# Optimization experiments

Hardware: AMD Instinct MI355X
Metric: run time of the kernel (lower is better)

The kernel has to match this reference:

```python
import math
import jax
import jax.numpy as jnp
from jax import lax

D_MODEL = 1024
BATCH = 8
SEQ = 2048
DEPTH = 4
DEC_BATCH = 128
DEC_SEQ = 1

N_META = 16
NORM_EPS = 1e-6
CHUNK = 64
CONV_W = 4
N_BRANCH = 3

RW_HEADS = 8
RW_HD = 64
RW_W = RW_HEADS * RW_HD
RW_DECAY_LORA = 64
RW_AAA_LORA = 64
RW_SHIFT_W = 3 * RW_W + RW_DECAY_LORA + RW_AAA_LORA
RW_GN_EPS = 64e-5

SSM_HEADS = 8
SSM_HD = 64
SSM_W = SSM_HEADS * SSM_HD
SSM_STATE = 128
SSM_GROUPS = 2
SSM_CONV_CH = SSM_W + 2 * SSM_GROUPS * SSM_STATE

GDN_HEADS = 4
GDN_HD = 128
GDN_W = GDN_HEADS * GDN_HD
GDN_CONV_CH = 3 * GDN_W

OFF_RW = 0
OFF_RW_Z = OFF_RW + RW_SHIFT_W
OFF_SSM_Z = OFF_RW_Z + RW_W
OFF_SSM_XBC = OFF_SSM_Z + SSM_W
OFF_SSM_DT = OFF_SSM_XBC + SSM_CONV_CH
OFF_GDN_QKV = OFF_SSM_DT + SSM_HEADS
OFF_GDN_Z = OFF_GDN_QKV + GDN_CONV_CH
OFF_GDN_A = OFF_GDN_Z + GDN_W
OFF_GDN_B = OFF_GDN_A + GDN_HEADS
OFF_GATE = OFF_GDN_B + GDN_HEADS
D_IN_PROJ = OFF_GATE + N_BRANCH * D_MODEL

F32 = jnp.float32


def rmsnorm(x, w, eps=NORM_EPS):
    xf = x.astype(F32)
    return xf * lax.rsqrt(jnp.mean(xf * xf, axis=-1, keepdims=True) + eps) * w.astype(F32)


def l2norm(x, eps=1e-6):
    return x * lax.rsqrt(jnp.sum(x * x, axis=-1, keepdims=True) + eps)


def chunk_len(L):
    return CHUNK if L % CHUNK == 0 else L


def causal_conv(u, buf, w):
    L = u.shape[1]
    full = jnp.concatenate([buf.astype(F32), u], axis=1)
    out = full[:, 0:L] * w[0]
    for i in range(1, CONV_W):
        out = out + full[:, i:i + L] * w[i]
    return out, full[:, L:]


def run_segments(fn, seqs, state, split):
    if split:
        y0, state = fn(*[s[:, :split] for s in seqs], state)
        y1, state = fn(*[s[:, split:] for s in seqs], state)
        return jnp.concatenate([y0, y1], axis=1), state
    return fn(*seqs, state)


def wkv7_scan(r, logw, k, v, a, b, s0):
    def step(S, inp):
        r_t, lw_t, k_t, v_t, a_t, b_t = inp
        sa = jnp.einsum('bhvk,bhk->bhv', S, a_t)
        S = (S * jnp.exp(lw_t)[:, :, None, :] + sa[..., None] * b_t[:, :, None, :]
             + v_t[..., None] * k_t[:, :, None, :])
        return S, jnp.einsum('bhvk,bhk->bhv', S, r_t)
    xs = tuple(jnp.moveaxis(t, 1, 0) for t in (r, logw, k, v, a, b))
    S, ys = lax.scan(step, s0, xs)
    return jnp.moveaxis(ys, 0, 1), S


def rwkv7_mix(p_rw, wkv0, prev0, mu, w0, w2, a0, a2, k_k, k_a, r_k, gn_w, gn_b):
    Bsz, L, _ = p_rw.shape
    shifted = jnp.concatenate([prev0.astype(F32)[:, None], p_rw[:, :-1]], axis=1)
    u = p_rw + (shifted - p_rw) * mu
    r = u[..., :RW_W]
    k = u[..., RW_W:2 * RW_W]
    v = u[..., 2 * RW_W:3 * RW_W]
    wd = u[..., 3 * RW_W:3 * RW_W + RW_DECAY_LORA]
    ad = u[..., 3 * RW_W + RW_DECAY_LORA:]
    w = -jax.nn.softplus(-(w0 + jnp.tanh(wd) @ w2)) - 0.5
    log_decay = -jnp.exp(w)
    a = jax.nn.sigmoid(a0 + ad @ a2)
    hs = lambda t: t.reshape(Bsz, L, RW_HEADS, RW_HD)
    kk = l2norm(hs(k * k_k))
    k = k * (1.0 + (a - 1.0) * k_a)
    r, k, v, a, log_decay = (hs(t) for t in (r, k, v, a, log_decay))
    y, wkv1 = wkv7_scan(r, log_decay, k, v, -kk, kk * a, wkv0.astype(F32))
    mean = jnp.mean(y, axis=-1, keepdims=True)
    var = jnp.mean(jnp.square(y - mean), axis=-1, keepdims=True)
    y = ((y - mean) * lax.rsqrt(var + RW_GN_EPS)).reshape(Bsz, L, RW_W) * gn_w + gn_b
    bonus = jnp.sum(r * k * r_k, axis=-1, keepdims=True) * v
    return y + bonus.reshape(Bsz, L, RW_W), wkv1, p_rw[:, -1]


def ssd_chunked(x, dt, a, bm, cm, h0):
    Bsz, L, H, P = x.shape
    R = H // SSM_GROUPS
    c = chunk_len(L)
    n = L // c
    x = x.reshape(Bsz, n, c, SSM_GROUPS, R, P)
    dt = dt.reshape(Bsz, n, c, SSM_GROUPS, R)
    bm = bm.reshape(Bsz, n, c, SSM_GROUPS, SSM_STATE)
    cm = cm.reshape(Bsz, n, c, SSM_GROUPS, SSM_STATE)
    acs = jnp.cumsum(dt * a.reshape(SSM_GROUPS, R), axis=2)
    xdt = x * dt[..., None]
    acs_t = jnp.moveaxis(acs, 2, -1)
    tri = jnp.tril(jnp.ones((c, c), dtype=bool))
    seg = jnp.exp(jnp.where(tri, acs_t[..., :, None] - acs_t[..., None, :], -jnp.inf))
    cb = jnp.einsum('bnigs,bnjgs->bngij', cm, bm)
    y_diag = jnp.einsum('bngrij,bnjgrp->bnigrp', cb[:, :, :, None] * seg, xdt)
    decay_end = jnp.exp(acs[:, :, -1:] - acs)
    st = jnp.einsum('bncgs,bncgr,bncgrp->bngrps', bm, decay_end, xdt)
    tot = jnp.exp(acs[:, :, -1])

    def step(h, inp):
        t, s = inp
        return h * t[..., None, None] + s, h
    hN, h_prev = lax.scan(step, h0.reshape(Bsz, SSM_GROUPS, R, P, SSM_STATE),
                          (jnp.moveaxis(tot, 1, 0), jnp.moveaxis(st, 1, 0)))
    h_prev = jnp.moveaxis(h_prev, 0, 1)
    y_off = jnp.einsum('bnigs,bngrps,bnigr->bnigrp', cm, h_prev, jnp.exp(acs))
    return (y_diag + y_off).reshape(Bsz, L, H, P), hN.reshape(Bsz, H, P, SSM_STATE)


def mamba2_mix(xbc_pre, dt_raw, z, ssm0, conv0, conv_w, conv_b, dt_bias, a_log, d_skip, norm_w, split):
    Bsz, L, _ = xbc_pre.shape
    xbc, conv1 = causal_conv(xbc_pre, conv0, conv_w)
    xbc = jax.nn.silu(xbc + conv_b)
    xs = xbc[..., :SSM_W].reshape(Bsz, L, SSM_HEADS, SSM_HD)
    bm = xbc[..., SSM_W:SSM_W + SSM_GROUPS * SSM_STATE].reshape(Bsz, L, SSM_GROUPS, SSM_STATE)
    cm = xbc[..., SSM_W + SSM_GROUPS * SSM_STATE:].reshape(Bsz, L, SSM_GROUPS, SSM_STATE)
    dt = jax.nn.softplus(dt_raw + dt_bias)
    a = -jnp.exp(a_log.astype(F32))
    y, ssm1 = run_segments(lambda x_, dt_, b_, c_, h_: ssd_chunked(x_, dt_, a, b_, c_, h_),
                           (xs, dt, bm, cm), ssm0.astype(F32), split)
    y = (y + xs * d_skip[:, None]).reshape(Bsz, L, SSM_W)
    g = (y * jax.nn.silu(z)).reshape(Bsz, L, SSM_GROUPS, SSM_W // SSM_GROUPS)
    g = g * lax.rsqrt(jnp.mean(g * g, axis=-1, keepdims=True) + 1e-5)
    return g.reshape(Bsz, L, SSM_W) * norm_w, ssm1, conv1


def gdn_chunked(q, k, v, g, beta, s0):
    Bsz, L, H, D = q.shape
    c = chunk_len(L)
    n = L // c
    blk = lambda t: t.reshape(Bsz, n, c, H, D).transpose(0, 3, 1, 2, 4)
    q, k, v = blk(q), blk(k), blk(v)
    g = g.reshape(Bsz, n, c, H).transpose(0, 3, 1, 2)
    beta = beta.reshape(Bsz, n, c, H).transpose(0, 3, 1, 2)
    gcs = jnp.cumsum(g, axis=-1)
    idx = jnp.arange(c)
    incl = idx[:, None] >= idx[None, :]
    strict = idx[:, None] > idx[None, :]
    decay = jnp.exp(jnp.where(incl, gcs[..., :, None] - gcs[..., None, :], -jnp.inf))
    kb = k * beta[..., None]
    a_mat = jnp.where(strict, jnp.einsum('bhnid,bhnjd->bhnij', kb, k) * decay, 0.0)
    rhs = jnp.concatenate([v * beta[..., None], kb * jnp.exp(gcs)[..., None]], axis=-1)
    sol = lax.linalg.triangular_solve(a_mat, rhs, left_side=True, lower=True, unit_diagonal=True)
    u, w_cum = sol[..., :D], sol[..., D:]
    qk = jnp.where(incl, jnp.einsum('bhnid,bhnjd->bhnij', q, k) * decay, 0.0)
    q_dec = q * jnp.exp(gcs)[..., None]
    k_dec = k * jnp.exp(gcs[..., -1:] - gcs)[..., None]
    g_tot = jnp.exp(gcs[..., -1])

    def step(S, inp):
        u_c, w_c, qd_c, qk_c, kd_c, gt_c = inp
        v_new = u_c - jnp.einsum('bhck,bhkv->bhcv', w_c, S)
        o_c = jnp.einsum('bhck,bhkv->bhcv', qd_c, S) + jnp.einsum('bhij,bhjv->bhiv', qk_c, v_new)
        S = S * gt_c[..., None, None] + jnp.einsum('bhck,bhcv->bhkv', kd_c, v_new)
        return S, o_c
    xs = tuple(jnp.moveaxis(t, 2, 0) for t in (u, w_cum, q_dec, qk, k_dec, g_tot))
    S, o = lax.scan(step, s0, xs)
    return o.transpose(1, 0, 3, 2, 4).reshape(Bsz, L, H, D), S


def gdn_mix(qkv_pre, a_raw, b_raw, z, gdn0, conv0, conv_w, dt_bias, a_log, norm_w, split):
    Bsz, L, _ = qkv_pre.shape
    qkv, conv1 = causal_conv(qkv_pre, conv0, conv_w)
    qkv = jax.nn.silu(qkv)
    hs = lambda t: t.reshape(Bsz, L, GDN_HEADS, GDN_HD)
    q = l2norm(hs(qkv[..., :GDN_W])) * (GDN_HD ** -0.5)
    k = l2norm(hs(qkv[..., GDN_W:2 * GDN_W]))
    v = hs(qkv[..., 2 * GDN_W:])
    g = -jnp.exp(a_log.astype(F32)) * jax.nn.softplus(a_raw + dt_bias)
    beta = jax.nn.sigmoid(b_raw)
    o, gdn1 = run_segments(gdn_chunked, (q, k, v, g, beta), gdn0.astype(F32), split)
    o = o * lax.rsqrt(jnp.mean(o * o, axis=-1, keepdims=True) + 1e-6) * norm_w
    return o.reshape(Bsz, L, GDN_W) * jax.nn.silu(z), gdn1, conv1


def mixer_layer(x, st, p, split):
    wkv0, prev0, ssm0, sconv0, gdn0, gconv0 = st
    Bsz, T, _ = x.shape
    h = rmsnorm(x, p['norm_w'])
    proj = h @ p['w_in']
    rw, wkv1, prev1 = rwkv7_mix(proj[..., OFF_RW:OFF_RW + RW_SHIFT_W], wkv0, prev0, p['rw_mu'],
                                p['rw_w0'], p['rw_w2'], p['rw_a0'], p['rw_a2'], p['rw_k_k'],
                                p['rw_k_a'], p['rw_r_k'], p['rw_gn_w'], p['rw_gn_b'])
    rw = rw * jax.nn.silu(proj[..., OFF_RW_Z:OFF_RW_Z + RW_W])
    sm, ssm1, sconv1 = mamba2_mix(proj[..., OFF_SSM_XBC:OFF_SSM_XBC + SSM_CONV_CH],
                                  proj[..., OFF_SSM_DT:OFF_SSM_DT + SSM_HEADS],
                                  proj[..., OFF_SSM_Z:OFF_SSM_Z + SSM_W], ssm0, sconv0,
                                  p['ssm_conv_w'], p['ssm_conv_b'], p['ssm_dt_bias'],
                                  p['ssm_a_log'], p['ssm_d'], p['ssm_norm_w'], split)
    gd, gdn1, gconv1 = gdn_mix(proj[..., OFF_GDN_QKV:OFF_GDN_QKV + GDN_CONV_CH],
                               proj[..., OFF_GDN_A:OFF_GDN_A + GDN_HEADS],
                               proj[..., OFF_GDN_B:OFF_GDN_B + GDN_HEADS],
                               proj[..., OFF_GDN_Z:OFF_GDN_Z + GDN_W], gdn0, gconv0,
# ... rest of the reference not shown
```

## Files before the change

### kernel.hip

```cpp
#include <hip/hip_runtime.h>
#include <hip/hip_cooperative_groups.h>
#include <cstdio>
namespace cg = cooperative_groups;

#ifndef MULTI_LAUNCH
#define MULTI_LAUNCH 0
#endif

typedef unsigned short bf16_t;
using bf16x8 = __attribute__((ext_vector_type(8))) short;
using f32x4 = __attribute__((ext_vector_type(4))) float;
using u32x4 = __attribute__((ext_vector_type(4))) unsigned;

constexpr int DM = 1024;
constexpr int LP = 2064;
constexpr int NTP = 8 * LP;
constexpr int NT = NTP + 128;
constexpr int DEPTH = 4;
constexpr int DPROJ = 8848;
constexpr int PRE_W = 4352;
constexpr int POST_W = 4608;
constexpr int NPAD = PRE_W + POST_W;
constexpr int PC_RW = 0, PC_XBC = 1664, PC_QKV = 2688, PC_DT = 4224, PC_GA = 4232, PC_GB = 4236;
constexpr int QC_RWZ = 0, QC_SSMZ = 512, QC_GDNZ = 1024, QC_GATE = 1536;

constexpr size_t SZ_X = (size_t)NT * 1024 * 4;
constexpr size_t SZ_PRE = (size_t)NT * PRE_W * 2;
constexpr size_t SZ_POST = (size_t)NT * POST_W * 2;
constexpr size_t OFF_X = 0;
constexpr size_t OFF_PRE = OFF_X + SZ_X;
constexpr size_t OFF_POST = OFF_PRE + SZ_PRE;
constexpr size_t OFF_SCAN = OFF_POST + SZ_POST;
constexpr size_t OFF_RWW = OFF_SCAN;
constexpr size_t OFF_RW5 = OFF_RWW + (size_t)NT * 512 * 4;
constexpr size_t OFF_RWSC = OFF_RW5 + (size_t)NT * 5 * 512 * 2;
constexpr size_t OFF_SXBC = OFF_RWSC + (size_t)NT * 32 * 4;
constexpr size_t OFF_SDT = OFF_SXBC + (size_t)NT * 1024 * 2;
constexpr size_t OFF_GQKV = OFF_SDT + (size_t)NT * 16 * 4;
constexpr size_t OFF_GSC = OFF_GQKV + (size_t)NT * 1536 * 2;
constexpr size_t OFF_STAT = OFF_GSC + (size_t)NT * 16 * 4;
constexpr size_t OFF_WIN = OFF_STAT + (size_t)NT * 32 * 4;
constexpr size_t OFF_WBR = OFF_WIN + (size_t)NPAD * 1024 * 2;
constexpr size_t OFF_WOUT = OFF_WBR + (size_t)3 * 1024 * 512 * 2;
constexpr size_t OFF_W2T = OFF_WOUT + (size_t)1024 * 1024 * 2;
constexpr size_t OFF_A2T = OFF_W2T + (size_t)512 * 64 * 2;
constexpr size_t OFF_BAR = OFF_A2T + (size_t)512 * 64 * 2;
constexpr size_t BAR_BYTES = 3456 * 4;
constexpr size_t WS_NEED = OFF_BAR + 16384;
constexpr size_t OFF_H = OFF_SCAN;
constexpr size_t OFF_BR = OFF_PRE;
constexpr size_t OFF_MERGED = OFF_PRE + (size_t)NT * 1536 * 2;

constexpr size_t O_YP = 0;
constexpr size_t O_YS = O_YP + (size_t)8 * 2048 * 1024;
constexpr size_t O_P_WKV = O_YS + (size_t)128 * 1024;
constexpr size_t O_P_SHIFT = O_P_WKV + (size_t)4 * 8 * 8 * 64 * 64;
constexpr size_t O_P_SSM = O_P_SHIFT + (size_t)4 * 8 * 1664;
constexpr size_t O_P_SCONV = O_P_SSM + (size_t)4 * 8 * 8 * 64 * 128;
constexpr size_t O_P_GDN = O_P_SCONV + (size_t)4 * 8 * 3 * 1024;
constexpr size_t O_P_GCONV = O_P_GDN + (size_t)4 * 8 * 4 * 128 * 128;
constexpr size_t O_S_WKV = O_P_GCONV + (size_t)4 * 8 * 3 * 1536;
constexpr size_t O_S_SHIFT = O_S_WKV + (size_t)4 * 128 * 8 * 64 * 64;
constexpr size_t O_S_SSM = O_S_SHIFT + (size_t)4 * 128 * 1664;
constexpr size_t O_S_SCONV = O_S_SSM + (size_t)4 * 128 * 8 * 64 * 128;
constexpr size_t O_S_GDN = O_S_SCONV + (size_t)4 * 128 * 3 * 1024;
constexpr size_t O_S_GCONV = O_S_GDN + (size_t)4 * 128 * 4 * 128 * 128;
constexpr size_t O_TOTAL = O_S_GCONV + (size_t)4 * 128 * 3 * 1536;

constexpr int SMEM_BYTES = 73728;
constexpr int LDS_STRIDE = 64;

struct Params {
  const float* in[36];
  float* out;
  char* ws;
};

__device__ __forceinline__ bf16_t f2bf(float f) {
  unsigned u = __float_as_uint(f);
  u += 0x7fffu + ((u >> 16) & 1u);
  return (bf16_t)(u >> 16);
}
__device__ __forceinline__ float bf2f(bf16_t h) { return __uint_as_float(((unsigned)h) << 16); }
// ... 261 lines not shown
      ss = wave_sum(ss);
      const float rs = rsqrtf(ss * (1.f / 1024.f) + 1e-6f);
      const float4* nw = (const float4*)(p.in[9] + (size_t)l * 1024);
#pragma unroll
      for (int i = 0; i < 4; ++i) {
        if (l == 0) ((float4*)(X + (size_t)row * 1024))[lane + 64 * i] = v[i];
        const float4 w = nw[lane + 64 * i];
        uint2 o;
        o.x = pack2(v[i].x * rs * w.x, v[i].y * rs * w.y);
        o.y = pack2(v[i].z * rs * w.z, v[i].w * rs * w.w);
        *(uint2*)(H + (size_t)row * 1024 + (lane + 64 * i) * 4) = o;
      }
    } else {
      int t = it - n_row_items;
      if (t < n_in) {
        if (l == 0) {
          const int nt = t >> 4, kt = t & 15;
          convert_tile<true>(p.in[10] + (size_t)l * 1024 * DPROJ, DPROJ, nt * 64, kt * 64,
                             (bf16_t*)(p.ws + OFF_WIN), 1024, smem);
        }
      } else if (t < n_in + n_br) {
        t -= n_in;
        const int b = t / 128, r = t - b * 128;
        const int nt = r >> 3, kt = r & 7;
        convert_tile<false>(p.in[31 + b] + (size_t)l * 512 * 1024, 1024, nt * 64, kt * 64,
                            (bf16_t*)(p.ws + OFF_WBR) + (size_t)b * 1024 * 512, 512, smem);
      } else if (t < n_in + n_br + n_out) {
        t -= n_in + n_br;
        const int nt = t >> 4, kt = t & 15;
        convert_tile<false>(p.in[34] + (size_t)l * 1024 * 1024, 1024, nt * 64, kt * 64,
                            (bf16_t*)(p.ws + OFF_WOUT), 1024, smem);
      } else {
        t -= n_in + n_br + n_out;
        if (l == 0) {
          const int which = t >> 3, nt = t & 7;
          convert_tile<false>(p.in[which ? 15 : 13] + (size_t)l * 64 * 512, 512, nt * 64, 0,
                              (bf16_t*)(p.ws + (which ? OFF_A2T : OFF_W2T)), 64, smem);
        }
      }
    }
  }
}

__device__ __forceinline__ void phase_gemm_in(const Params& p, char* smem) {
  const bf16_t* H = (const bf16_t*)(p.ws + OFF_H);
  const bf16_t* W = (const bf16_t*)(p.ws + OFF_WIN);
  bf16_t* PRE = (bf16_t*)(p.ws + OFF_PRE);
  bf16_t* POST = (bf16_t*)(p.ws + OFF_POST);
  const int tid_ = otid(); const int lane = tid_ & 63, wave = tid_ >> 6, wm = wave >> 1, wn = wave & 1;
  const int MT = NT / 256, NTn = NPAD / 128;
  const int iters = tile_iters(MT, NTn);
  for (int it = 0; it < iters; ++it) {
    int mt, nt;
    if (!tile_at(it, MT, NTn, mt, nt)) break;
    f32x4 acc[8][4];
#pragma unroll
    for (int i = 0; i < 8; ++i)
#pragma unroll
      for (int j = 0; j < 4; ++j) acc[i][j] = (f32x4){0.f, 0.f, 0.f, 0.f};
    gemm_core_big(H + (size_t)mt * 256 * 1024, 1024, W + (size_t)nt * 128 * 1024, 1024, 1024, acc, smem);
    bf16_t* dst; int ldd, ncol0;
    if (nt < PRE_W / 128) { dst = PRE; ldd = PRE_W; ncol0 = nt * 128; }
    else { dst = POST; ldd = POST_W; ncol0 = (nt - PRE_W / 128) * 128; }
#pragma unroll
    for (int i = 0; i < 8; ++i) {
      const int m = mt * 256 + wm * 128 + i * 16 + (lane & 15);
#pragma unroll
// ... 344 lines not shown
    const float nega = -__expf(p.in[29][l * 4 + wave]);
    const float dtb = p.in[28][l * 4 + wave];
#pragma unroll
    for (int k = 0; k < 8; ++k) {
      float val[3][2];
#pragma unroll
      for (int i = 0; i < 3; ++i) {
        const float a0 = bflo(x[i][k]) * w[i][0].x + bflo(x[i][k + 1]) * w[i][1].x + bflo(x[i][k + 2]) * w[i][2].x + bflo(x[i][k + 3]) * w[i][3].x;
        const float a1 = bfhi(x[i][k]) * w[i][0].y + bfhi(x[i][k + 1]) * w[i][1].y + bfhi(x[i][k + 2]) * w[i][2].y + bfhi(x[i][k + 3]) * w[i][3].y;
        val[i][0] = siluf_(a0); val[i][1] = siluf_(a1);
      }
      const int row = row0 + k;
      const float ssq = wave_sum(val[0][0] * val[0][0] + val[0][1] * val[0][1]);
      const float ssk = wave_sum(val[1][0] * val[1][0] + val[1][1] * val[1][1]);
      const float rq = rsqrtf(ssq + 1e-6f) * 0.08838834764831845f;
      const float rk = rsqrtf(ssk + 1e-6f);
      const unsigned uq = pack2(val[0][0] * rq, val[0][1] * rq);
      const unsigned uk = pack2(val[1][0] * rk, val[1][1] * rk);
      const unsigned uv = pack2(val[2][0], val[2][1]);
      const float qk = wave_sum(bflo(uq) * bflo(uk) + bfhi(uq) * bfhi(uk));
      *(unsigned*)(GQKV + (size_t)row * 1536 + 2 * tid) = uq;
      *(unsigned*)(GQKV + (size_t)row * 1536 + 512 + 2 * tid) = uk;
      *(unsigned*)(GQKV + (size_t)row * 1536 + 1024 + 2 * tid) = uv;
      if (lane == 0) {
        const int h = wave;
        const float g = nega * softplusf_(bf2f(PRE[(size_t)row * PRE_W + PC_GA + h]) + dtb);
        *(float4*)(GSC + ((size_t)row * 4 + h) * 4) =
            make_float4(__expf(g), sigmoidf_(bf2f(PRE[(size_t)row * PRE_W + PC_GB + h])), qk, 0.f);
      }
    }
  }
}

__device__ __forceinline__ void phase_prep(const Params& p, int l, char* smem) {
  const int ng = NT / 16;
  const int nc = NT / 8;
  for (int it = blockIdx.x; it < ng + nc; it += gridDim.x) {
    if (it < ng) prep_rwkv(p, l, it, smem); else prep_conv(p, l, it - ng);
  }
}

using f32x2 = __attribute__((ext_vector_type(2))) float;
__device__ __forceinline__ f32x2 lo2(const f32x4& v) { return __builtin_shufflevector(v, v, 0, 1); }
__device__ __forceinline__ f32x2 hi2(const f32x4& v) { return __builtin_shufflevector(v, v, 2, 3); }
__device__ __forceinline__ f32x2 splat2(float x) { return (f32x2){x, x}; }

__device__ __forceinline__ void cvt8(const u32x4& u, float4& lo, float4& hi) {
  lo = make_float4(bflo(u.x), bfhi(u.x), bflo(u.y), bfhi(u.y));
  hi = make_float4(bflo(u.z), bfhi(u.z), bflo(u.w), bfhi(u.w));
}

#define SCAN_INTERLEAVE(nds, nvalu)                                   \
  _Pragma("unroll") for (int i_ = 0; i_ < (nds); ++i_) {               \
    __builtin_amdgcn_sched_group_barrier(0x100, 1, 0);                 \
    __builtin_amdgcn_sched_group_barrier(0x002, (nvalu), 0);           \
  }
struct RwP { f32x4 pw; u32x4 pb[3]; float4 psc; uint2 zn; };
struct SsP { u32x4 pb[3]; float2 psc; uint2 zn; };
struct GdP { u32x4 pb[3]; float4 psc; unsigned zn; };
struct RwRegs { f32x4 a[2], wr[2], w[2], b[2], k[2]; f32x4 sc; f32x2 v; };
__device__ __forceinline__ void rw_load(RwRegs& R, const float* vb, const float* sb, int t, int k0, int vrow0) {
  const float* vt = vb + t * 384 + k0;
#pragma unroll
  for (int q = 0; q < 2; ++q) {
    R.a[q] = *(const f32x4*)(vt + q * 4);
    R.wr[q] = *(const f32x4*)(vt + 128 + q * 4);
    R.w[q] = *(const f32x4*)(vt + 64 + q * 4);
    R.b[q] = *(const f32x4*)(vt + 192 + q * 4);
    R.k[q] = *(const f32x4*)(vt + 256 + q * 4);
  }
  R.v = *(const f32x2*)(vb + t * 384 + 320 + vrow0);
  R.sc = *(const f32x4*)(sb + t * 4);
}
__device__ __forceinline__ f32x2 rw_step(f32x2 (&S)[2][4], const RwRegs& R) {
  float sa[2], sy[2];
#pragma unroll
  for (int r = 0; r < 2; ++r) {
    f32x2 a0 = S[r][0] * lo2(R.a[0]);
    f32x2 a1 = S[r][1] * hi2(R.a[0]);
    f32x2 y0 = S[r][0] * lo2(R.wr[0]);
    f32x2 y1 = S[r][1] * hi2(R.wr[0]);
    a0 += S[r][2] * lo2(R.a[1]);
    a1 += S[r][3] * hi2(R.a[1]);
    y0 += S[r][2] * lo2(R.wr[1]);
    y1 += S[r][3] * hi2(R.wr[1]);
    a0 += a1; y0 += y1;
    sa[r] = a0.x + a0.y; sy[r] = y0.x + y0.y;
  }
  sa[0] = red8(sa[0]); sa[1] = red8(sa[1]); sy[0] = red8(sy[0]); sy[1] = red8(sy[1]);
  f32x2 yv;
#pragma unroll
  for (int r = 0; r < 2; ++r) {
    const float vr = r ? R.v.y : R.v.x;
    const f32x2 sa2 = splat2(sa[r]), vv2 = splat2(vr);
    S[r][0] = S[r][0] * lo2(R.w[0]) + (sa2 * lo2(R.b[0]) + vv2 * lo2(R.k[0]));
    S[r][1] = S[r][1] * hi2(R.w[0]) + (sa2 * hi2(R.b[0]) + vv2 * hi2(R.k[0]));
    S[r][2] = S[r][2] * lo2(R.w[1]) + (sa2 * lo2(R.b[1]) + vv2 * lo2(R.k[1]));
    S[r][3] = S[r][3] * hi2(R.w[1]) + (sa2 * hi2(R.b[1]) + vv2 * hi2(R.k[1]));
    const float y = sy[r] + sa[r] * R.sc.x + vr * R.sc.y;
    if (r) yv.y = y; else yv.x = y;
  }
  return yv;
}

__device__ __forceinline__ void scan_rwkv(const Params& p, int l, int seq, int h, char* smem) {
  float* vec = (float*)smem;
  float* scb = vec + 2 * 16 * 384;
  float* yb = scb + 2 * 16 * 4;
  const int tid = otid(), lane = tid & 63, wave = tid >> 6;
  const int vrow0 = wave * 16 + (lane >> 3) * 2, part = lane & 7, k0 = part * 8;
  int T, row0; const float* st_in; float* st_out;
  if (seq < 8) { T = LP; row0 = seq * LP; st_in = nullptr; st_out = p.out + O_P_WKV + (((size_t)l * 8 + seq) * 8 + h) * 4096; }
  else { const int b = seq - 8; T = 1; row0 = NTP + b;
         st_in = p.in[2] + (((size_t)l * 128 + b) * 8 + h) * 4096;
         st_out = p.out + O_S_WKV + (((size_t)l * 128 + b) * 8 + h) * 4096; }
  f32x2 S[2][4];
  if (st_in) {
#pragma unroll
    for (int r = 0; r < 2; ++r)
#pragma unroll
      for (int q = 0; q < 2; ++q) {
        const f32x4 v = *(const f32x4*)(st_in + (vrow0 + r) * 64 + k0 + q * 4);
        S[r][2 * q] = lo2(v); S[r][2 * q + 1] = hi2(v);
      }
  } else {
#pragma unroll
    for (int r = 0; r < 2; ++r)
#pragma unroll
      for (int i = 0; i < 4; ++i) S[r][i] = splat2(0.f);
  }
  const float* RWW = (const float*)(p.ws + OFF_RWW);
  const bf16_t* RW5 = (const bf16_t*)(p.ws + OFF_RW5);
  const float* RWSC = (const float*)(p.ws + OFF_RWSC);
  const bf16_t* POST = (const bf16_t*)(p.ws + OFF_POST);
  bf16_t* BR = (bf16_t*)(p.out + O_YP);
  const int st_t = tid >> 4, st_j = tid & 15;
  const float4 gw = *(const float4*)(p.in[19] + (size_t)l * 512 + h * 64 + st_j * 4);
  const float4 gb = *(const float4*)(p.in[20] + (size_t)l * 512 + h * 64 + st_j * 4);
// ... 18 lines not shown
    P.zn = *(const uint2*)(POST + oZ + cc * POST_W);
    P.pb[0] = *(const u32x4*)(RW5 + oB[0] + cc * 2560);
    P.pb[1] = *(const u32x4*)(RW5 + oB[1] + cc * 2560);
    if (tid < 128) P.pb[2] = *(const u32x4*)(RW5 + oB[2] + cc * 2560);
    if (tid < 16) P.psc = *(const float4*)(RWSC + oS + cc * 32);
  };
  int sB_[3];
#pragma unroll
  for (int i = 0; i < 3; ++i) {
    const int idx = (tid + 256 * i < 640) ? tid + 256 * i : 0;
    const int arr = idx >> 7, rem = idx & 127, tt = rem >> 3, chn = rem & 7;
    sB_[i] = tt * 384 + ((arr == 0) ? 0 : arr + 1) * 64 + chn * 8;
  }
  const int sW_ = st_t * 384 + 64 + st_j * 4;
  auto stage = [&](const RwP& P, int buf)
  {
    float* vb_ = vec + buf * 16 * 384;
    *(f32x4*)(vb_ + sW_) = P.pw;
    float4 lo, hi;
    cvt8(P.pb[0], lo, hi); *(float4*)(vb_ + sB_[0]) = lo; *(float4*)(vb_ + sB_[0] + 4) = hi;
    cvt8(P.pb[1], lo, hi); *(float4*)(vb_ + sB_[1]) = lo; *(float4*)(vb_ + sB_[1] + 4) = hi;
    if (tid < 128) { cvt8(P.pb[2], lo, hi); *(float4*)(vb_ + sB_[2]) = lo; *(float4*)(vb_ + sB_[2] + 4) = hi; }
    if (tid < 16) *(float4*)(scb + buf * 64 + tid * 4) = P.psc;
  };
  RwP P0{}, P1{};
  __syncthreads();
  prefetch(P0, 0);
  stage(P0, 0);
  zc = P0.zn;
  if (nch > 1) prefetch(P1, 1);
  __syncthreads();
  auto body = [&](int c, RwP& Pfree, const RwP& Pfull) {
    const int cur = c & 1;
    prefetch(Pfree, min(c + 2, nch - 1));
    const int nsteps = min(16, T - c * 16);
    const float* vb = vec + cur * 16 * 384;
    const float* sb = scb + cur * 64;
    RwRegs RA, RB;
    float* ydummy = yb + 16 * 64 + tid * 2;
    rw_load(RA, vb, sb, 0, k0, vrow0);
    for (int t = 0; t < nsteps; t += 2) {
      rw_load(RB, vb, sb, min(t + 1, 15), k0, vrow0);
      const f32x2 y0v = rw_step(S, RA);
      *(f32x2*)((part == 0) ? (yb + t * 64 + vrow0) : ydummy) = y0v;
      SCAN_INTERLEAVE(13, 4);
      if (t + 1 < nsteps) {
        rw_load(RA, vb, sb, min(t + 2, 15), k0, vrow0);
        const f32x2 y1v = rw_step(S, RB);
        *(f32x2*)((part == 0) ? (yb + (t + 1) * 64 + vrow0) : ydummy) = y1v;
        SCAN_INTERLEAVE(13, 4);
      }
    }
    __syncthreads();
    {
      const int t = st_t, c4 = st_j * 4;
      const bool valid = t < nsteps;
      const float4 y = *(const float4*)(yb + t * 64 + c4);
      float s = red16(y.x + y.y + y.z + y.w);
      const float mean = s * (1.f / 64.f);
      const float d0 = y.x - mean, d1 = y.y - mean, d2 = y.z - mean, d3 = y.w - mean;
      const float var = red16(d0 * d0 + d1 * d1 + d2 * d2 + d3 * d3) * (1.f / 64.f);
      const float rstd = rsqrtf(var + 64e-5f);
      if (valid) {
        const int row = row0 + c * 16 + t;
        const float rks = sb[t * 4 + 2];
        const float4 v4 = *(const float4*)(vb + t * 384 + 320 + c4);
// ... 22 lines not shown

struct SsRegs { f32x4 B[4], C[4]; f32x2 sc; f32x2 x; };
__device__ __forceinline__ void ss_load(SsRegs& R, const float* vb, const float* sb, int t, int n0, int prow0) {
  const float* vt = vb + t * 320;
#pragma unroll
  for (int q = 0; q < 4; ++q) {
    R.B[q] = *(const f32x4*)(vt + n0 + q * 4);
    R.C[q] = *(const f32x4*)(vt + 128 + n0 + q * 4);
  }
  R.x = *(const f32x2*)(vt + 256 + prow0);
  R.sc = *(const f32x2*)(sb + t * 2);
}
__device__ __forceinline__ f32x2 ss_step(f32x2 (&S)[2][8], const SsRegs& R) {
  const f32x2 dA2 = splat2(R.sc.y);
  f32x2 out;
#pragma unroll
  for (int r = 0; r < 2; ++r) {
    const f32x2 xdt2 = splat2((r ? R.x.y : R.x.x) * R.sc.x);
    f32x2 y0 = splat2(0.f), y1 = splat2(0.f);
#pragma unroll
    for (int q = 0; q < 4; ++q) {
      S[r][2 * q] = S[r][2 * q] * dA2 + xdt2 * lo2(R.B[q]);
      S[r][2 * q + 1] = S[r][2 * q + 1] * dA2 + xdt2 * hi2(R.B[q]);
      y0 += S[r][2 * q] * lo2(R.C[q]);
      y1 += S[r][2 * q + 1] * hi2(R.C[q]);
    }
    y0 += y1;
    const float y = red8(y0.x + y0.y);
    if (r) out.y = y; else out.x = y;
  }
  return out;
}

__device__ __forceinline__ void scan_ssm(const Params& p, int l, int seq, int h, char* smem) {
  float* vec = (float*)smem;
  float* scb = vec + 2 * 16 * 320;
  float* yb = scb + 2 * 16 * 2;
  const int tid = otid(), lane = tid & 63, wave = tid >> 6;
  const int prow0 = wave * 16 + (lane >> 3) * 2, part = lane & 7, n0 = part * 16;
  const int g = h >> 2;
  int T, row0; const float* st_in; float* st_out;
  if (seq < 8) { T = LP; row0 = seq * LP; st_in = nullptr; st_out = p.out + O_P_SSM + (((size_t)l * 8 + seq) * 8 + h) * 8192; }
  else { const int b = seq - 8; T = 1; row0 = NTP + b;
         st_in = p.in[4] + (((size_t)l * 128 + b) * 8 + h) * 8192;
         st_out = p.out + O_S_SSM + (((size_t)l * 128 + b) * 8 + h) * 8192; }
  f32x2 S[2][8];
  if (st_in) {
#pragma unroll
    for (int r = 0; r < 2; ++r)
#pragma unroll
      for (int q = 0; q < 4; ++q) {
        const f32x4 v = *(const f32x4*)(st_in + (prow0 + r) * 128 + n0 + q * 4);
        S[r][2 * q] = lo2(v); S[r][2 * q + 1] = hi2(v);
      }
  } else {
#pragma unroll
    for (int r = 0; r < 2; ++r)
#pragma unroll
      for (int i = 0; i < 8; ++i) S[r][i] = splat2(0.f);
  }
  const bf16_t* SXBC = (const bf16_t*)(p.ws + OFF_SXBC);
  const float* SDT = (const float*)(p.ws + OFF_SDT);
  const bf16_t* POST = (const bf16_t*)(p.ws + OFF_POST);
  bf16_t* BR = (bf16_t*)(p.out + O_YP);
  float* STAT = (float*)(p.ws + OFF_STAT);
  const float dskip = p.in[25][l * 8 + h];
  const int nch = (T + 15) >> 4;
// ... 18 lines not shown
  {
    const int cc = c * 16;
    P.pb[0] = *(const u32x4*)(SXBC + oB[0] + cc * 1024);
    P.pb[1] = *(const u32x4*)(SXBC + oB[1] + cc * 1024);
    if (tid < 128) P.pb[2] = *(const u32x4*)(SXBC + oB[2] + cc * 1024);
    P.zn = *(const uint2*)(POST + oZ + cc * POST_W);
    if (tid < 16) P.psc = *(const float2*)(SDT + oS + cc * 16);
  };
  int sB_[3];
#pragma unroll
  for (int i = 0; i < 3; ++i) {
    const int idx = (tid + 256 * i < 640) ? tid + 256 * i : 0;
    const int tt = idx / 40, chn = idx - tt * 40;
    sB_[i] = tt * 320 + chn * 8;
  }
  auto stage = [&](const SsP& P, int buf)
  {
    float* vb_ = vec + buf * 16 * 320;
    float4 lo, hi;
    cvt8(P.pb[0], lo, hi); *(float4*)(vb_ + sB_[0]) = lo; *(float4*)(vb_ + sB_[0] + 4) = hi;
    cvt8(P.pb[1], lo, hi); *(float4*)(vb_ + sB_[1]) = lo; *(float4*)(vb_ + sB_[1] + 4) = hi;
    if (tid < 128) { cvt8(P.pb[2], lo, hi); *(float4*)(vb_ + sB_[2]) = lo; *(float4*)(vb_ + sB_[2] + 4) = hi; }
    if (tid < 16) *(float2*)(scb + buf * 32 + tid * 2) = P.psc;
  };
  SsP P0{}, P1{};
  __syncthreads();
  prefetch(P0, 0);
  stage(P0, 0);
  zc = P0.zn;
  if (nch > 1) prefetch(P1, 1);
  __syncthreads();
  auto body = [&](int c, SsP& Pfree, const SsP& Pfull) {
    const int cur = c & 1;
    prefetch(Pfree, min(c + 2, nch - 1));
    const int nsteps = min(16, T - c * 16);
    const float* vb = vec + cur * 16 * 320;
    const float* sb = scb + cur * 32;
    SsRegs RA, RB;
    float* ydummy = yb + 16 * 64 + tid * 2;
    ss_load(RA, vb, sb, 0, n0, prow0);
    for (int t = 0; t < nsteps; t += 2) {
      ss_load(RB, vb, sb, min(t + 1, 15), n0, prow0);
      const f32x2 y0v = ss_step(S, RA);
      *(f32x2*)((part == 0) ? (yb + t * 64 + prow0) : ydummy) = y0v;
      SCAN_INTERLEAVE(10, 5);
      if (t + 1 < nsteps) {
        ss_load(RA, vb, sb, min(t + 2, 15), n0, prow0);
        const f32x2 y1v = ss_step(S, RB);
        *(f32x2*)((part == 0) ? (yb + (t + 1) * 64 + prow0) : ydummy) = y1v;
        SCAN_INTERLEAVE(10, 5);
      }
    }
    __syncthreads();
    {
      const int t = st_t, c4 = st_j * 4;
      const bool valid = t < nsteps;
      const int row = row0 + c * 16 + (valid ? t : 0);
      const float4 y = *(const float4*)(yb + t * 64 + c4);
      const float4 x = *(const float4*)(vb + t * 320 + 256 + c4);
      const float g0 = (y.x + dskip * x.x) * siluf_(bflo(zc.x));
      const float g1 = (y.y + dskip * x.y) * siluf_(bfhi(zc.x));
      const float g2 = (y.z + dskip * x.z) * siluf_(bflo(zc.y));
      const float g3 = (y.w + dskip * x.w) * siluf_(bfhi(zc.y));
      const float ssq = red16(g0 * g0 + g1 * g1 + g2 * g2 + g3 * g3);
      if (valid) {
        uint2 o; o.x = pack2(g0, g1); o.y = pack2(g2, g3);
// ... 19 lines not shown
struct GdRegs { f32x4 q[4], k[4]; f32x4 sc; float v; };
__device__ __forceinline__ void gd_load(GdRegs& R, const float* vb, const float* sb, int t, int k0, int cl) {
  const float* vt = vb + t * 288;
#pragma unroll
  for (int q = 0; q < 4; ++q) {
    R.q[q] = *(const f32x4*)(vt + k0 + q * 4);
    R.k[q] = *(const f32x4*)(vt + 128 + k0 + q * 4);
  }
  R.v = vt[256 + cl];
  R.sc = *(const f32x4*)(sb + t * 4);
}
__device__ __forceinline__ float gd_step(f32x2 (&S)[8], const GdRegs& R) {
  f32x2 k0a = splat2(0.f), k1a = splat2(0.f), q0a = splat2(0.f), q1a = splat2(0.f);
#pragma unroll
  for (int q = 0; q < 4; ++q) {
    k0a += S[2 * q] * lo2(R.k[q]);
    k1a += S[2 * q + 1] * hi2(R.k[q]);
    q0a += S[2 * q] * lo2(R.q[q]);
    q1a += S[2 * q + 1] * hi2(R.q[q]);
  }
  k0a += k1a; q0a += q1a;
  const float dK = red8(k0a.x + k0a.y), dQ = red8(q0a.x + q0a.y);
  const float vn = R.sc.y * (R.v - R.sc.x * dK);
  const float o = R.sc.x * dQ + R.sc.z * vn;
  const f32x2 al2 = splat2(R.sc.x), vn2 = splat2(vn);
#pragma unroll
  for (int q = 0; q < 4; ++q) {
    S[2 * q] = S[2 * q] * al2 + lo2(R.k[q]) * vn2;
    S[2 * q + 1] = S[2 * q + 1] * al2 + hi2(R.k[q]) * vn2;
  }
  return o;
}

__device__ __forceinline__ void scan_gdn(const Params& p, int l, int seq, int h, int qt, char* smem) {
  float* vec = (float*)smem;
  float* scb = vec + 2 * 16 * 288;
  float* yb = scb + 2 * 16 * 4;
  const int tid = otid(), lane = tid & 63, wave = tid >> 6;
  const int cl = wave * 8 + (lane >> 3), part = lane & 7, k0 = part * 16;
  const int col = qt * 32 + cl;
  int T, row0; const float* st_in; float* st_out;
  if (seq < 8) { T = LP; row0 = seq * LP; st_in = nullptr; st_out = p.out + O_P_GDN + (((size_t)l * 8 + seq) * 4 + h) * 16384; }
  else { const int b = seq - 8; T = 1; row0 = NTP + b;
         st_in = p.in[6] + (((size_t)l * 128 + b) * 4 + h) * 16384;
         st_out = p.out + O_S_GDN + (((size_t)l * 128 + b) * 4 + h) * 16384; }
  f32x2 S[8];
  if (st_in) {
#pragma unroll
    for (int i = 0; i < 8; ++i) {
      S[i].x = st_in[(size_t)(k0 + 2 * i) * 128 + col];
      S[i].y = st_in[(size_t)(k0 + 2 * i + 1) * 128 + col];
    }
  } else {
#pragma unroll
    for (int i = 0; i < 8; ++i) S[i] = splat2(0.f);
  }
  const bf16_t* GQKV = (const bf16_t*)(p.ws + OFF_GQKV);
  const float* GSC = (const float*)(p.ws + OFF_GSC);
  const bf16_t* POST = (const bf16_t*)(p.ws + OFF_POST);
  bf16_t* BR = (bf16_t*)(p.out + O_YP);
  float* STAT = (float*)(p.ws + OFF_STAT);
  const int nch = (T + 15) >> 4;
  unsigned zc = 0;
  const int st_t = tid >> 4, st_j = tid & 15;

  const int tcl = (T >= 16) ? 1 : 0;
  const int oZ = (row0 + st_t * tcl) * POST_W + QC_GDNZ + h * 128 + qt * 32 + st_j * 2;
// ... 13 lines not shown
  {
    const int cc = c * 16;
    P.pb[0] = *(const u32x4*)(GQKV + oB[0] + cc * 1536);
    P.pb[1] = *(const u32x4*)(GQKV + oB[1] + cc * 1536);
    if (tid < 64) P.pb[2] = *(const u32x4*)(GQKV + oB[2] + cc * 1536);
    P.zn = *(const unsigned*)(POST + oZ + cc * POST_W);
    if (tid < 16) P.psc = *(const float4*)(GSC + oS + cc * 16);
  };
  int sB_[3];
#pragma unroll
  for (int i = 0; i < 3; ++i) {
    const int idx = (tid + 256 * i < 576) ? tid + 256 * i : 0;
    const int tt = idx / 36, chn = idx - tt * 36;
    sB_[i] = tt * 288 + chn * 8;
  }
  auto stage = [&](const GdP& P, int buf)
  {
    float* vb_ = vec + buf * 16 * 288;
    float4 lo, hi;
    cvt8(P.pb[0], lo, hi); *(float4*)(vb_ + sB_[0]) = lo; *(float4*)(vb_ + sB_[0] + 4) = hi;
    cvt8(P.pb[1], lo, hi); *(float4*)(vb_ + sB_[1]) = lo; *(float4*)(vb_ + sB_[1] + 4) = hi;
    if (tid < 64) { cvt8(P.pb[2], lo, hi); *(float4*)(vb_ + sB_[2]) = lo; *(float4*)(vb_ + sB_[2] + 4) = hi; }
    if (tid < 16) *(float4*)(scb + buf * 64 + tid * 4) = P.psc;
  };
  GdP P0{}, P1{};
  __syncthreads();
  prefetch(P0, 0);
  stage(P0, 0);
  zc = P0.zn;
  if (nch > 1) prefetch(P1, 1);
  __syncthreads();
  auto body = [&](int c, GdP& Pfree, const GdP& Pfull) {
    const int cur = c & 1;
    prefetch(Pfree, min(c + 2, nch - 1));
    const int nsteps = min(16, T - c * 16);
    const float* vb = vec + cur * 16 * 288;
    const float* sb = scb + cur * 64;
    GdRegs RA, RB;
    float* ydummy = yb + 16 * 32 + tid;
    gd_load(RA, vb, sb, 0, k0, cl);
    for (int t = 0; t < nsteps; t += 2) {
      gd_load(RB, vb, sb, min(t + 1, 15), k0, cl);
      const float o0v = gd_step(S, RA);
      *((part == 0) ? (yb + t * 32 + cl) : ydummy) = o0v;
      SCAN_INTERLEAVE(10, 4);
      if (t + 1 < nsteps) {
        gd_load(RA, vb, sb, min(t + 2, 15), k0, cl);
        const float o1v = gd_step(S, RB);
        *((part == 0) ? (yb + (t + 1) * 32 + cl) : ydummy) = o1v;
        SCAN_INTERLEAVE(10, 4);
      }
    }
    __syncthreads();
    {
      const int t = st_t, c2 = st_j * 2;
      const bool valid = t < nsteps;
      const int row = row0 + c * 16 + (valid ? t : 0);
      const float2 o = *(const float2*)(yb + t * 32 + c2);
      const float ssq = red16(o.x * o.x + o.y * o.y);
      if (valid) {
        *(unsigned*)(BR + (size_t)row * 1536 + 1024 + h * 128 + qt * 32 + c2) =
            pack2(o.x * siluf_(bflo(zc)), o.y * siluf_(bfhi(zc)));
        if (st_j == 0) STAT[(size_t)row * 32 + 16 + h * 4 + qt] = ssq;
      }
    }
    if (c + 1 < nch) { stage(Pfull, cur ^ 1); zc = Pfull.zn; }
    __syncthreads();
  };
  for (int c = 0; c < nch; c += 2) {
    body(c, P0, P1);
    if (c + 1 < nch) body(c + 1, P1, P0);
  }
#pragma unroll
  for (int i = 0; i < 8; ++i) {
    st_out[(size_t)(k0 + 2 * i) * 128 + col] = S[i].x;
    st_out[(size_t)(k0 + 2 * i + 1) * 128 + col] = S[i].y;
  }
}

__device__ __forceinline__ void scan_item(const Params& p, int l, int idx, bool is_long, char* smem) {
  const int ns = is_long ? 8 : 128;
  const int sbase = is_long ? 0 : 8;
  const int n_rw = ns * 8, n_ss = ns * 8;
  if (idx < n_rw) { scan_rwkv(p, l, sbase + idx / 8, idx % 8, smem); return; }
  idx -= n_rw;
  if (idx < n_ss) { scan_ssm(p, l, sbase + idx / 8, idx % 8, smem); return; }
  idx -= n_ss;
  { const int s = idx / 16, r = idx % 16; scan_gdn(p, l, sbase + s, r >> 2, r & 3, smem); }
}

__device__ __forceinline__ void phase_scan(const Params& p, int l, char* smem) {
  const int G = gridDim.x, bid = blockIdx.x;
  const int nlong = 256, nshort = 4096;
  int v0, stride, limit;
  if (G >= nlong + 64) {
    if (bid < nlong) { v0 = bid; stride = G; limit = nlong; }
    else { v0 = bid; stride = G - nlong; limit = nlong + nshort; }
  } else { v0 = bid; stride = G; limit = nlong + nshort; }
  for (int v = v0; v < limit; v += stride) {
    const bool is_long = v < nlong;
    scan_item(p, l, is_long ? v : v - nlong, is_long, smem);
  }
  if (l + 1 < DEPTH) {
    const int n_in = (NPAD / 64) * 16, n_lora = 16;
    int w0, wstride;
    if (G >= nlong + 64) { w0 = (bid >= nlong) ? bid - nlong : n_in + n_lora; wstride = G - nlong; }
    else { w0 = bid; wstride = G; }
    __syncthreads();
    for (int t = w0; t < n_in + n_lora; t += wstride) {
      if (t < n_in) {
        const int nt = t >> 4, kt = t & 15;
        convert_tile<true>(p.in[10] + (size_t)(l + 1) * 1024 * DPROJ, DPROJ, nt * 64, kt * 64,
                           (bf16_t*)(p.ws + OFF_WIN), 1024, smem);
      } else {
        const int u = t - n_in;
        const int which = u >> 3, nt = u & 7;
        convert_tile<false>(p.in[which ? 15 : 13] + (size_t)(l + 1) * 64 * 512, 512, nt * 64, 0,
                            (bf16_t*)(p.ws + (which ? OFF_A2T : OFF_W2T)), 64, smem);
      }
    }
  }
}

__device__ __forceinline__ void phase_post(const Params& p, int l) {
  const int tid = otid(), lane = tid & 63, wave = tid >> 6;
  bf16_t* BR = (bf16_t*)(p.out + O_YP);
  const float* STAT = (const float*)(p.ws + OFF_STAT);
  const float* snw = p.in[26] + (size_t)l * 512;
  const float* gnw = p.in[30] + (size_t)l * 128;
  for (int it = blockIdx.x; it < NT / 4; it += gridDim.x) {
    const int row = it * 4 + wave;
    float rs; const float* nw;
    if (lane < 32) {
      const int g = lane >> 4;
      const float4 a = *(const float4*)(STAT + (size_t)row * 32 + g * 4);
      const float s = (a.x + a.y) + (a.z + a.w);
      rs = rsqrtf(s * (1.f / 256.f) + 1e-5f);
      nw = snw + lane * 16;
    } else {
      const int hh = (lane - 32) >> 3;
      const float4 a = *(const float4*)(STAT + (size_t)row * 32 + 16 + hh * 4);
      const float s = (a.x + a.y) + (a.z + a.w);
      rs = rsqrtf(s * (1.f / 128.f) + 1e-6f);
      nw = gnw + ((lane - 32) & 7) * 16;
    }
    bf16_t* ptr = BR + (size_t)row * 1536 + 512 + lane * 16;
#pragma unroll
    for (int q = 0; q < 2; ++q) {
      uint4 u = *(const uint4*)(ptr + q * 8);
      const float4 w0 = *(const float4*)(nw + q * 8);
      const float4 w1 = *(const float4*)(nw + q * 8 + 4);
      u.x = pack2(bflo(u.x) * rs * w0.x, bfhi(u.x) * rs * w0.y);
      u.y = pack2(bflo(u.y) * rs * w0.z, bfhi(u.y) * rs * w0.w);
// ... 183 lines not shown
            XB_SPIN(xb_ld(&bar[XB_XGEN(b.x)]) == gen, bar);
            __builtin_amdgcn_fence(__ATOMIC_ACQUIRE, "agent");
            asm volatile("s_waitcnt vmcnt(0)" ::: "memory");
        }
    }
    __syncthreads();
}


constexpr int PH_PER_LAYER = 7;
constexpr int N_PHASES = DEPTH * PH_PER_LAYER + 1;

__global__ void __launch_bounds__(256, 2) mega_kernel(Params p, int ph_begin, int ph_end) {
  __shared__ __attribute__((aligned(16))) char smem[SMEM_BYTES];
  __shared__ uint4 xb_words;
  if (threadIdx.x == 0) xb_words = make_uint4(0u, 0u, 0u, 0u);
  __syncthreads();
  const XcdBarrier xb = xcd_barrier_post((unsigned*)(p.ws + OFF_BAR), (volatile LAS unsigned*)&xb_words);
  for (int ph = ph_begin; ph < ph_end; ++ph) {
    if (ph == N_PHASES - 1) {
      phase_final(p);
    } else {
      const int l = ph / PH_PER_LAYER, k = ph - l * PH_PER_LAYER;
#ifdef DOUBLE_MASK
      const int nrep = ((DOUBLE_MASK >> k) & 1) ? 2 : 1;
      for (int rep = 0; rep < nrep; ++rep)
#endif
#ifndef PHMASK
#define PHMASK 0x7f
#endif
      switch (k) {
        case 0: if (PHMASK & 1) phase_norm_convert(p, l, smem); break;
        case 1: if (PHMASK & 2) phase_gemm_in(p, smem); break;
        case 2: if (PHMASK & 4) phase_prep(p, l, smem); break;
        case 3: if (PHMASK & 8) phase_scan(p, l, smem); break;
        case 4: if (PHMASK & 16) phase_post(p, l); break;
        case 5: if (PHMASK & 32) phase_gemm_merge(p, smem); break;
        default: if (PHMASK & 64) phase_gemm_out(p, smem); break;
      }
    }
    if (ph + 1 < ph_end) {
      if (ph == ph_begin) cg::this_grid().sync();
      else xcd_barrier(xb);
    }
  }
}

extern "C" void kernel_launch(void* const* d_in, const int* in_sizes, int n_in, void* d_out, int out_size, void* d_ws,
                              size_t ws_size, hipStream_t stream) {
  if (n_in < 36 || ws_size < WS_NEED || (size_t)out_size < O_TOTAL) {
    fprintf(stderr, "kernel_launch: unexpected sizes n_in=%d ws=%zu need=%zu out=%d\n", n_in, ws_size, WS_NEED, out_size);
    return;
  }
  static int grid_blocks = 0;
  if (!grid_blocks) {
    int dev = 0, cus = 0, per_cu = 0;
    hipGetDevice(&dev);
    hipDeviceGetAttribute(&cus, hipDeviceAttributeMultiprocessorCount, dev);
    hipOccupancyMaxActiveBlocksPerMultiprocessor(&per_cu, mega_kernel, 256, 0);
    if (per_cu > 2) per_cu = 2;
    if (per_cu < 1) per_cu = 1;
    grid_blocks = cus * per_cu;
  }
  Params p{};
  for (int i = 0; i < 36; ++i) p.in[i] = (const float*)d_in[i];
  p.out = (float*)d_out;
  p.ws = (char*)d_ws;
  (void)hipMemsetAsync((char*)d_ws + OFF_BAR, 0, BAR_BYTES, stream);
#if MULTI_LAUNCH
  for (int ph = 0; ph < N_PHASES; ++ph) {
    hipLaunchKernelGGL(mega_kernel, dim3(grid_blocks), dim3(256), 0, stream, p, ph, ph + 1);
  }
#else
  int b = 0, e = N_PHASES;
  void* args[] = {&p, &b, &e};
  hipError_t err = hipLaunchCooperativeKernel((void*)mega_kernel, dim3(grid_blocks), dim3(256), args, 0, stream);
  if (err != hipSuccess) fprintf(stderr, "cooperative launch failed: %s (grid %d)\n", hipGetErrorString(err), grid_blocks);
#endif
}
```

Measured before the change: 6.354 ms.

## Overlap conv prep of later sequence slabs with long-sequence scans via flags

Before, the prep phase finished completely before the scan phase began. Now conv prep for the long prompt sequences is split into three slabs. Only the first slab runs in the prep phase. The spare blocks then produce slabs 2 and 3 during the scan phase and publish per-slab completion flags, while the long-sequence SSM and GDN scans spin-wait on those flags just before prefetching chunks that need them. The aim is to hide prep work behind the long serial scans and cut the idle time of the non-long blocks. As a side effect, the LoRA weight transposes move into the layer's norm/convert phase. This adds flag polling, release/acquire fences, and a bounded-spin timeout that could silently proceed on stale data.

```diff
diff --git a/kernel.hip b/kernel.hip
--- a/kernel.hip
+++ b/kernel.hip
@@ -46,9 +46,9 @@
 constexpr size_t OFF_A2T = OFF_W2T + (size_t)512 * 64 * 2;
 constexpr size_t OFF_BAR = OFF_A2T + (size_t)512 * 64 * 2;
 constexpr size_t BAR_BYTES = 3456 * 4;
-constexpr size_t WS_NEED = OFF_BAR + 16384;
+constexpr size_t OFF_FLAGS = OFF_BAR + 16384;
+constexpr size_t WS_NEED = OFF_FLAGS + 1024;
 constexpr size_t OFF_H = OFF_SCAN;
-constexpr size_t OFF_BR = OFF_PRE;
 constexpr size_t OFF_MERGED = OFF_PRE + (size_t)NT * 1536 * 2;
 
 constexpr size_t O_YP = 0;
@@ -376,7 +376,7 @@
                             (bf16_t*)(p.ws + OFF_WOUT), 1024, smem);
       } else {
         t -= n_in + n_br + n_out;
-        if (l == 0) {
+        {
           const int which = t >> 3, nt = t & 7;
           convert_tile<false>(p.in[which ? 15 : 13] + (size_t)l * 64 * 512, 512, nt * 64, 0,
                               (bf16_t*)(p.ws + (which ? OFF_A2T : OFF_W2T)), 64, smem);
@@ -787,13 +787,28 @@
   }
 }
 
-__device__ __forceinline__ void phase_prep(const Params& p, int l, char* smem) {
-  const int ng = NT / 16;
-  const int nc = NT / 8;
-  for (int it = blockIdx.x; it < ng + nc; it += gridDim.x) {
-    if (it < ng) prep_rwkv(p, l, it, smem); else prep_conv(p, l, it - ng);
-  }
-}
+
+__device__ __forceinline__ unsigned ho_ld(const unsigned* p) { return __hip_atomic_load(p, __ATOMIC_RELAXED, __HIP_MEMORY_SCOPE_AGENT); }
+__device__ __forceinline__ void slab_publish(unsigned* flag) {
+  asm volatile("s_waitcnt vmcnt(0)" ::: "memory");
+  __syncthreads();
+  if (threadIdx.x == 0) {
+    __builtin_amdgcn_fence(__ATOMIC_RELEASE, "agent");
+    asm volatile("s_waitcnt vmcnt(0)" ::: "memory");
+    (void)__hip_atomic_fetch_add(flag, 1u, __ATOMIC_RELAXED, __HIP_MEMORY_SCOPE_AGENT);
+  }
+}
+__device__ __forceinline__ void slab_wait(const unsigned* flag, unsigned expect) {
+  if (threadIdx.x == 0) {
+    unsigned sp = 0;
+    while (ho_ld(flag) < expect) { __builtin_amdgcn_s_sleep(2); if (++sp > (1u << 20)) break; }
+    __builtin_amdgcn_fence(__ATOMIC_ACQUIRE, "agent");
+    asm volatile("s_waitcnt vmcnt(0)" ::: "memory");
+  }
+  __syncthreads();
+}
+constexpr int SLAB_CHUNKS = 43;
+constexpr int SLAB_GUARD = 8;
 
 using f32x2 = __attribute__((ext_vector_type(2))) float;
 __device__ __forceinline__ f32x2 lo2(const f32x4& v) { return __builtin_shufflevector(v, v, 0, 1); }
@@ -858,7 +873,7 @@
   return yv;
 }
 
-__device__ __forceinline__ void scan_rwkv(const Params& p, int l, int seq, int h, char* smem) {
+__device__ __forceinline__ void scan_rwkv(const Params& p, int l, int seq, int h, char* smem, const unsigned* wflags, unsigned wexpect) {
   float* vec = (float*)smem;
   float* scb = vec + 2 * 16 * 384;
   float* yb = scb + 2 * 16 * 4;
@@ -943,6 +958,8 @@
   __syncthreads();
   auto body = [&](int c, RwP& Pfree, const RwP& Pfull) {
     const int cur = c & 1;
+    if (wexpect && T > 16 && (c + 2 == SLAB_CHUNKS - SLAB_GUARD || c + 2 == 2 * SLAB_CHUNKS - SLAB_GUARD))
+      slab_wait(wflags + ((c + 2 == SLAB_CHUNKS - SLAB_GUARD) ? 0 : 16), wexpect);
     prefetch(Pfree, min(c + 2, nch - 1));
     const int nsteps = min(16, T - c * 16);
     const float* vb = vec + cur * 16 * 384;
@@ -1031,7 +1048,7 @@
   return out;
 }
 
-__device__ __forceinline__ void scan_ssm(const Params& p, int l, int seq, int h, char* smem) {
+__device__ __forceinline__ void scan_ssm(const Params& p, int l, int seq, int h, char* smem, const unsigned* wflags, unsigned wexpect) {
   float* vec = (float*)smem;
   float* scb = vec + 2 * 16 * 320;
   float* yb = scb + 2 * 16 * 2;
@@ -1116,6 +1133,8 @@
   __syncthreads();
   auto body = [&](int c, SsP& Pfree, const SsP& Pfull) {
     const int cur = c & 1;
+    if (wexpect && T > 16 && (c + 2 == SLAB_CHUNKS - SLAB_GUARD || c + 2 == 2 * SLAB_CHUNKS - SLAB_GUARD))
+      slab_wait(wflags + ((c + 2 == SLAB_CHUNKS - SLAB_GUARD) ? 0 : 16), wexpect);
     prefetch(Pfree, min(c + 2, nch - 1));
     const int nsteps = min(16, T - c * 16);
     const float* vb = vec + cur * 16 * 320;
@@ -1201,7 +1220,7 @@
   return o;
 }
 
-__device__ __forceinline__ void scan_gdn(const Params& p, int l, int seq, int h, int qt, char* smem) {
+__device__ __forceinline__ void scan_gdn(const Params& p, int l, int seq, int h, int qt, char* smem, const unsigned* wflags, unsigned wexpect) {
   float* vec = (float*)smem;
   float* scb = vec + 2 * 16 * 288;
   float* yb = scb + 2 * 16 * 4;
@@ -1281,6 +1300,8 @@
   __syncthreads();
   auto body = [&](int c, GdP& Pfree, const GdP& Pfull) {
     const int cur = c & 1;
+    if (wexpect && T > 16 && (c + 2 == SLAB_CHUNKS - SLAB_GUARD || c + 2 == 2 * SLAB_CHUNKS - SLAB_GUARD))
+      slab_wait(wflags + ((c + 2 == SLAB_CHUNKS - SLAB_GUARD) ? 0 : 16), wexpect);
     prefetch(Pfree, min(c + 2, nch - 1));
     const int nsteps = min(16, T - c * 16);
     const float* vb = vec + cur * 16 * 288;
@@ -1327,47 +1348,76 @@
   }
 }
 
-__device__ __forceinline__ void scan_item(const Params& p, int l, int idx, bool is_long, char* smem) {
+__device__ __forceinline__ void scan_item(const Params& p, int l, int idx, bool is_long, char* smem, const unsigned* wflags, unsigned wexpect) {
   const int ns = is_long ? 8 : 128;
   const int sbase = is_long ? 0 : 8;
   const int n_rw = ns * 8, n_ss = ns * 8;
-  if (idx < n_rw) { scan_rwkv(p, l, sbase + idx / 8, idx % 8, smem); return; }
+  if (idx < n_rw) { scan_rwkv(p, l, sbase + idx / 8, idx % 8, smem, wflags, 0u); return; }
   idx -= n_rw;
-  if (idx < n_ss) { scan_ssm(p, l, sbase + idx / 8, idx % 8, smem); return; }
+  if (idx < n_ss) { scan_ssm(p, l, sbase + idx / 8, idx % 8, smem, wflags, wexpect); return; }
   idx -= n_ss;
-  { const int s = idx / 16, r = idx % 16; scan_gdn(p, l, sbase + s, r >> 2, r & 3, smem); }
-}
-
-__device__ __forceinline__ void phase_scan(const Params& p, int l, char* smem) {
+  { const int s = idx / 16, r = idx % 16; scan_gdn(p, l, sbase + s, r >> 2, r & 3, smem, wflags, wexpect); }
+}
+
+__device__ __forceinline__ void prep_item(const Params& p, int l, bool producer, int slab, int i, char* smem) {
+  bool is_rw; int item;
+  if (!producer) {
+    if (i < 1040) { is_rw = true; item = i; }
+    else {
+      const int q = i - 1040;
+      is_rw = false;
+      if (q < 688) { const int b = q / 86, j = q - b * 86; item = b * 258 + j; }
+      else item = 2064 + (q - 688);
+    }
+  } else {
+    const int b = i / 86, j = i - b * 86;
+    is_rw = false; item = b * 258 + slab * 86 + j;
+  }
+  if (is_rw) prep_rwkv(p, l, item, smem); else prep_conv(p, l, item);
+}
+
+__device__ __forceinline__ void phase_prep_scan(const Params& p, int l, bool is_scan, char* smem) {
   const int G = gridDim.x, bid = blockIdx.x;
   const int nlong = 256, nshort = 4096;
-  int v0, stride, limit;
-  if (G >= nlong + 64) {
-    if (bid < nlong) { v0 = bid; stride = G; limit = nlong; }
-    else { v0 = bid; stride = G - nlong; limit = nlong + nshort; }
-  } else { v0 = bid; stride = G; limit = nlong + nshort; }
-  for (int v = v0; v < limit; v += stride) {
-    const bool is_long = v < nlong;
-    scan_item(p, l, is_long ? v : v - nlong, is_long, smem);
-  }
-  if (l + 1 < DEPTH) {
-    const int n_in = (NPAD / 64) * 16, n_lora = 16;
-    int w0, wstride;
-    if (G >= nlong + 64) { w0 = (bid >= nlong) ? bid - nlong : n_in + n_lora; wstride = G - nlong; }
-    else { w0 = bid; wstride = G; }
-    __syncthreads();
-    for (int t = w0; t < n_in + n_lora; t += wstride) {
-      if (t < n_in) {
-        const int nt = t >> 4, kt = t & 15;
+  const bool split = (G >= nlong + 64);
+  const bool producer = split && bid >= nlong;
+  unsigned* flags = (unsigned*)(p.ws + OFF_FLAGS) + l * 32;
+  const unsigned wexpect = split ? (unsigned)(G - nlong) : 0u;
+  const int nseg = is_scan ? 4 : (split ? 1 : 3);
+  for (int seg = 0; seg < nseg; ++seg) {
+    int kind, slab = 0, first, limit, stride;
+    if (!is_scan) {
+      kind = 0; slab = seg; first = bid; stride = G; limit = (seg == 0) ? (1040 + 688 + 16) : 688;
+    } else if (seg == 0 || seg == 2) {
+      kind = 0; slab = (seg == 0) ? 1 : 2; limit = 688;
+      if (producer) { first = bid - nlong; stride = G - nlong; } else { first = limit; stride = 1; }
+    } else if (seg == 1) {
+      kind = 1;
+      if (split) {
+        if (bid < nlong) { first = bid; stride = G; limit = nlong; }
+        else { first = bid; stride = G - nlong; limit = nlong + nshort; }
+      } else { first = bid; stride = G; limit = nlong + nshort; }
+    } else {
+      kind = 2;
+      const int n_conv = (NPAD / 64) * 16;
+      limit = (l + 1 < DEPTH) ? n_conv : 0;
+      if (split) { first = producer ? bid - nlong : limit; stride = producer ? G - nlong : 1; }
+      else { first = bid; stride = G; }
+      __syncthreads();
+    }
+    for (int i = first; i < limit; i += stride) {
+      if (kind == 0) {
+        prep_item(p, l, is_scan || seg > 0, slab, i, smem);
+      } else if (kind == 1) {
+        const bool is_long = i < nlong;
+        scan_item(p, l, is_long ? i : i - nlong, is_long, smem, flags, is_long ? wexpect : 0u);
+      } else {
+        const int nt = i >> 4, kt = i & 15;
         convert_tile<true>(p.in[10] + (size_t)(l + 1) * 1024 * DPROJ, DPROJ, nt * 64, kt * 64,
                            (bf16_t*)(p.ws + OFF_WIN), 1024, smem);
-      } else {
-        const int u = t - n_in;
-        const int which = u >> 3, nt = u & 7;
-        convert_tile<false>(p.in[which ? 15 : 13] + (size_t)(l + 1) * 64 * 512, 512, nt * 64, 0,
-                            (bf16_t*)(p.ws + (which ? OFF_A2T : OFF_W2T)), 64, smem);
-      }
-    }
+      }
+    }
+    if (is_scan && kind == 0 && producer) slab_publish(flags + (slab - 1) * 16);
   }
 }
 
@@ -1617,8 +1667,8 @@
       switch (k) {
         case 0: if (PHMASK & 1) phase_norm_convert(p, l, smem); break;
         case 1: if (PHMASK & 2) phase_gemm_in(p, smem); break;
-        case 2: if (PHMASK & 4) phase_prep(p, l, smem); break;
-        case 3: if (PHMASK & 8) phase_scan(p, l, smem); break;
+        case 2:
+        case 3: if (PHMASK & 12) phase_prep_scan(p, l, k == 3, smem); break;
         case 4: if (PHMASK & 16) phase_post(p, l); break;
         case 5: if (PHMASK & 32) phase_gemm_merge(p, smem); break;
         default: if (PHMASK & 64) phase_gemm_out(p, smem); break;
@@ -1651,7 +1701,7 @@
   for (int i = 0; i < 36; ++i) p.in[i] = (const float*)d_in[i];
   p.out = (float*)d_out;
   p.ws = (char*)d_ws;
-  (void)hipMemsetAsync((char*)d_ws + OFF_BAR, 0, BAR_BYTES, stream);
+  (void)hipMemsetAsync((char*)d_ws + OFF_BAR, 0, 16384 + 1024, stream);
 #if MULTI_LAUNCH
   for (int ph = 0; ph < N_PHASES; ++ph) {
     hipLaunchKernelGGL(mega_kernel, dim3(grid_blocks), dim3(256), 0, stream, p, ph, ph + 1);
```

After: 6.187 ms. -2.6%, faster.
